# Kernel optimization log

Measured on AMD Instinct MI355X. Metric: run time of the kernel, lower is better.

Reference implementation:

```python
"""Hybrid parallel-head-group backbone block for a latent diffusion / flow-matching generator.

Each layer: adaLN modulation -> RMSNorm -> one combined input projection whose columns feed three head groups
(multi-head latent attention with 2-D axial rotary key, 2-D neighbourhood attention with relative position bias,
Fourier token mixing) -> concatenation -> one output projection -> gated residual; then adaLN -> RMSNorm -> gated
MLP with centred depthwise convolution -> gated residual. Context tokens are an un-noised prefix processed by the
same weights (modulated by c_ctx), reading only context tokens; latent tokens read latent + context tokens.

Inputs: x (BATCH, SEQ, D_MODEL), c (BATCH, D_MODEL), ctx (BATCH, CTX_LEN, D_MODEL), c_ctx (D_MODEL,),
per-layer weights stacked on a leading DEPTH axis, g_final (D_MODEL,).
Output: latent stream (BATCH, SEQ, D_MODEL).
"""
import jax, jax.numpy as jnp
from jax import lax
import numpy as np

D_MODEL = 2048
BATCH = 4
SEQ = 4096
DEPTH = 2

GRID_W = 64
CTX_LEN = 256
EPS = 1e-6

MLA_HEADS = 8
MLA_NOPE = 128
MLA_ROPE = 64
MLA_V = 128
MLA_Q_RANK = 512
MLA_KV_RANK = 512
MLA_SCALE = (MLA_NOPE + MLA_ROPE) ** -0.5
ROPE_BASE = 10000.0

NA_HEADS = 4
NA_HEAD_DIM = 128
NA_KH = 8
NA_KW = 16
NA_SCALE = NA_HEAD_DIM ** -0.5

FN_GROUPS = 4
FN_CH = 128

MLA_WIDTH = MLA_HEADS * MLA_V
NA_WIDTH = NA_HEADS * NA_HEAD_DIM
FN_WIDTH = FN_GROUPS * FN_CH
MIX_WIDTH = MLA_WIDTH + NA_WIDTH + FN_WIDTH
IN_SPLITS = (MLA_Q_RANK, MLA_KV_RANK, MLA_ROPE, NA_WIDTH, NA_WIDTH, NA_WIDTH, FN_WIDTH)
IN_COLS = sum(IN_SPLITS)

D_FF = 5632
CONV_W = 3
Q_BLOCK = 128


def rmsnorm(x, g):
    xf = x.astype(jnp.float32)
    y = xf * lax.rsqrt(jnp.mean(xf * xf, axis=-1, keepdims=True) + EPS)
    return (y * g.astype(jnp.float32)).astype(x.dtype)


def split_columns(u):
    offs = np.cumsum(IN_SPLITS)[:-1].tolist()
    return jnp.split(u, offs, axis=-1)


def axial_angles(rows, cols):
    n = MLA_ROPE // 4
    freqs = ROPE_BASE ** (-jnp.arange(n, dtype=jnp.float32) / n)
    ang_r = rows.astype(jnp.float32)[:, None, None] * freqs
    ang_c = cols.astype(jnp.float32)[:, None, None] * freqs
    return ang_r, ang_c


def rotate(x, ang):
    n = x.shape[-1] // 2
    x1, x2 = x[..., :n], x[..., n:]
    cos, sin = jnp.cos(ang).astype(x.dtype), jnp.sin(ang).astype(x.dtype)
    return jnp.concatenate([x1 * cos - x2 * sin, x2 * cos + x1 * sin], axis=-1)


def axial_rope(x, ang_r, ang_c):
    h = x.shape[-1] // 2
    return jnp.concatenate([rotate(x[..., :h], ang_r), rotate(x[..., h:], ang_c)], axis=-1)


def mla_qkv(c_q, c_kv, k_r, g_q, w_uq, g_kv, w_ukv, angles):
    B, L, _ = c_q.shape
    q = (rmsnorm(c_q, g_q) @ w_uq).reshape(B, L, MLA_HEADS, MLA_NOPE + MLA_ROPE)
    kv = (rmsnorm(c_kv, g_kv) @ w_ukv).reshape(B, L, MLA_HEADS, MLA_NOPE + MLA_V)
    q_nope, q_rope = q[..., :MLA_NOPE], q[..., MLA_NOPE:]
    k_nope, v = kv[..., :MLA_NOPE], kv[..., MLA_NOPE:]
    k_rope = k_r[:, :, None, :]
    if angles is not None:
        q_rope = axial_rope(q_rope, *angles)
        k_rope = axial_rope(k_rope, *angles)
    q = jnp.concatenate([q_nope, q_rope], axis=-1)
    k = jnp.concatenate([k_nope, jnp.broadcast_to(k_rope, (B, L, MLA_HEADS, MLA_ROPE))], axis=-1)
    return q, k, v


def blocked_attention(q, k, v, scale):
    B, L, H, dq = q.shape
    dv = v.shape[-1]
    nb = L // Q_BLOCK
    qb = q.reshape(B, nb, Q_BLOCK, H, dq).transpose(1, 0, 2, 3, 4)

    def one_block(qi):
        s = jnp.einsum('bqhd,bkhd->bhqk', qi, k, preferred_element_type=jnp.float32) * scale
        p = jax.nn.softmax(s, axis=-1).astype(v.dtype)
        return jnp.einsum('bhqk,bkhd->bqhd', p, v)

    o = lax.map(one_block, qb)
    return o.transpose(1, 0, 2, 3, 4).reshape(B, L, H * dv)


def neighborhood_attention(q, k, v, k_ctx, v_ctx, rpb):
    B, S, H, d = q.shape
    rows = S // GRID_W
    kh = min(NA_KH, rows)
    qg = q.reshape(B, rows, GRID_W, H, d)
    kg = k.reshape(B, rows, GRID_W, H, d)
    vg = v.reshape(B, rows, GRID_W, H, d)
    w_idx = jnp.arange(GRID_W)
    col_start = jnp.clip(w_idx - NA_KW // 2, 0, GRID_W - NA_KW)
    col_idx = col_start[:, None] + jnp.arange(NA_KW)
    rel_col = col_idx - w_idx[:, None] + (NA_KW - 1)
    nwin = kh * NA_KW

    def one_row(r):
        rs = jnp.clip(r - kh // 2, 0, rows - kh)
        q_r = lax.dynamic_index_in_dim(qg, r, axis=1, keepdims=False)
        k_rows = lax.dynamic_slice_in_dim(kg, rs, kh, axis=1)
        v_rows = lax.dynamic_slice_in_dim(vg, rs, kh, axis=1)
        k_win = k_rows[:, :, col_idx]
        v_win = v_rows[:, :, col_idx]
        rel_row = rs + jnp.arange(kh) - r + (NA_KH - 1)
        bias = rpb[:, rel_row[None, :, None], rel_col[:, None, :]]
        s_win = jnp.einsum('bwhd,bawjhd->bhwaj', q_r, k_win, preferred_element_type=jnp.float32) * NA_SCALE
        s_win = s_win + bias.astype(jnp.float32)
        s_ctx = jnp.einsum('bwhd,bchd->bhwc', q_r, k_ctx, preferred_element_type=jnp.float32) * NA_SCALE
        s = jnp.concatenate([s_win.reshape(B, H, GRID_W, nwin), s_ctx], axis=-1)
        p = jax.nn.softmax(s, axis=-1).astype(v.dtype)
        p_win = p[..., :nwin].reshape(B, H, GRID_W, kh, NA_KW)
        p_ctx = p[..., nwin:]
        return (jnp.einsum('bhwaj,bawjhd->bwhd', p_win, v_win)
                + jnp.einsum('bhwc,bchd->bwhd', p_ctx, v_ctx))

    o = lax.map(one_row, jnp.arange(rows))
    return o.transpose(1, 0, 2, 3, 4).reshape(B, S, H * d)


def fourier_mix(f, w_fnet):
    B, L, _ = f.shape
    fg = f.reshape(B, L, FN_GROUPS, FN_CH).astype(jnp.float32)
    spec = jnp.fft.fft2(fg, axes=(1, 3), norm='ortho').real.astype(f.dtype)
    return jnp.einsum('blgc,gcd->blgd', spec, w_fnet).reshape(B, L, FN_WIDTH)


def conv_ffn(h, w_up, conv_w, conv_b, w_down):
    L = h.shape[1]
    u = h @ w_up
    up = jnp.pad(u, ((0, 0), (CONV_W // 2, CONV_W // 2), (0, 0)))
    u = sum(up[:, j:j + L] * conv_w[j] for j in range(CONV_W)) + conv_b
    gate, val = jnp.split(u, 2, axis=-1)
    return (jax.nn.silu(gate) * val) @ w_down


def heads(t, n_heads):
    B, L, _ = t.shape
    return t.reshape(B, L, n_heads, -1)


def setup_inputs(seed: int = 0) -> dict:
    key = jax.random.key(seed)
    ks = jax.random.split(key, 24)
    D = D_MODEL

    def nrm(k, shape, scale):
        return jax.random.normal(k, shape, jnp.float32) * scale

    return {
        'x': nrm(ks[0], (BATCH, SEQ, D), 1.0),
        'c': nrm(ks[1], (BATCH, D), 1.0),
        'ctx': nrm(ks[2], (BATCH, CTX_LEN, D), 1.0),
        'c_ctx': nrm(ks[3], (D,), 1.0),
        'w_mod': nrm(ks[4], (DEPTH, D, 6 * D), D ** -0.5),
        'b_mod': nrm(ks[5], (DEPTH, 6 * D), 0.02),
        'g_attn': 1.0 + nrm(ks[6], (DEPTH, D), 0.02),
        'g_ffn': 1.0 + nrm(ks[7], (DEPTH, D), 0.02),
        'w_in': nrm(ks[8], (DEPTH, D, IN_COLS), D ** -0.5),
        'g_q': 1.0 + nrm(ks[9], (DEPTH, MLA_Q_RANK), 0.02),
        'w_uq': nrm(ks[10], (DEPTH, MLA_Q_RANK, MLA_HEADS * (MLA_NOPE + MLA_ROPE)), MLA_Q_RANK ** -0.5),
        'g_kv': 1.0 + nrm(ks[11], (DEPTH, MLA_KV_RANK), 0.02),
        'w_ukv': nrm(ks[12], (DEPTH, MLA_KV_RANK, MLA_HEADS * (MLA_NOPE + MLA_V)), MLA_KV_RANK ** -0.5),
        'na_rpb': nrm(ks[13], (DEPTH, NA_HEADS, 2 * NA_KH - 1, 2 * NA_KW - 1), 0.1),
        'w_fnet': nrm(ks[14], (DEPTH, FN_GROUPS, FN_CH, FN_CH), FN_CH ** -0.5),
        'w_out': nrm(ks[15], (DEPTH, MIX_WIDTH, D), MIX_WIDTH ** -0.5),
        'w_up': nrm(ks[16], (DEPTH, D, 2 * D_FF), D ** -0.5),
        'conv_w': nrm(ks[17], (DEPTH, CONV_W, 2 * D_FF), CONV_W ** -0.5),
        'conv_b': nrm(ks[18], (DEPTH, 2 * D_FF), 0.02),
        'w_down': nrm(ks[19], (DEPTH, D_FF, D), D_FF ** -0.5),
        'g_final': 1.0 + nrm(ks[20], (D,), 0.02),
    }


def reference(x, c, ctx, c_ctx, w_mod, b_mod, g_attn, g_ffn, w_in, g_q, w_uq, g_kv, w_ukv,
              na_rpb, w_fnet, w_out, w_up, conv_w, conv_b, w_down, g_final):
    S = x.shape[1]
    pos = jnp.arange(S)
    angles = axial_angles(pos // GRID_W, pos % GRID_W)
    xc = ctx
    mod_in = jax.nn.silu(c)
    modc_in = jax.nn.silu(c_ctx)

    for l in range(DEPTH):
        ctx_out = l < DEPTH - 1
        sh1, sc1, gt1, sh2, sc2, gt2 = jnp.split((mod_in @ w_mod[l] + b_mod[l])[:, None, :], 6, axis=-1)
        csh1, csc1, cgt1, csh2, csc2, cgt2 = jnp.split(modc_in @ w_mod[l] + b_mod[l], 6, axis=-1)

        h = rmsnorm(x, g_attn[l]) * (1 + sc1) + sh1
        hc = rmsnorm(xc, g_attn[l]) * (1 + csc1) + csh1
        cq, ckv, kr, qn, kn, vn, f = split_columns(h @ w_in[l])
        cq_c, ckv_c, kr_c, qn_c, kn_c, vn_c, f_c = split_columns(hc @ w_in[l])

        q_m, k_m, v_m = mla_qkv(cq, ckv, kr, g_q[l], w_uq[l], g_kv[l], w_ukv[l], angles)
        q_mc, k_mc, v_mc = mla_qkv(cq_c, ckv_c, kr_c, g_q[l], w_uq[l], g_kv[l], w_ukv[l], None)
        o_mla = blocked_attention(q_m, jnp.concatenate([k_m, k_mc], axis=1),
                                  jnp.concatenate([v_m, v_mc], axis=1), MLA_SCALE)
        kn_c, vn_c = heads(kn_c, NA_HEADS), heads(vn_c, NA_HEADS)
        o_na = neighborhood_attention(heads(qn, NA_HEADS), heads(kn, NA_HEADS), heads(vn, NA_HEADS),
                                      kn_c, vn_c, na_rpb[l])
        o_fn = fourier_mix(f, w_fnet[l])
        x = x + gt1 * (jnp.concatenate([o_mla, o_na, o_fn], axis=-1) @ w_out[l])

        if ctx_out:
            o_mla_c = blocked_attention(q_mc, k_mc, v_mc, MLA_SCALE)
            o_na_c = blocked_attention(heads(qn_c, NA_HEADS), kn_c, vn_c, NA_SCALE)
            o_fn_c = fourier_mix(f_c, w_fnet[l])
            xc = xc + cgt1 * (jnp.concatenate([o_mla_c, o_na_c, o_fn_c], axis=-1) @ w_out[l])

        h2 = rmsnorm(x, g_ffn[l]) * (1 + sc2) + sh2
        x = x + gt2 * conv_ffn(h2, w_up[l], conv_w[l], conv_b[l], w_down[l])
        if ctx_out:
            h2c = rmsnorm(xc, g_ffn[l]) * (1 + csc2) + csh2
            xc = xc + cgt2 * conv_ffn(h2c, w_up[l], conv_w[l], conv_b[l], w_down[l])

    return rmsnorm(x, g_final)
```

## Files before the change

kernel.hip:

```cpp
#include <hip/hip_runtime.h>
#include <hip/hip_cooperative_groups.h>
#include <cstdio>
namespace cg = cooperative_groups;

#define LAS __attribute__((address_space(3)))
#define GAS __attribute__((address_space(1)))
template <class T> __device__ __forceinline__ T* as_global(T* p) { return p; }
#define DI __device__ __forceinline__
typedef unsigned short bf16_t;
typedef short bf16x8 __attribute__((ext_vector_type(8)));
typedef short s16x4 __attribute__((ext_vector_type(4)));
typedef float f32x4 __attribute__((ext_vector_type(4)));
typedef float f32x2 __attribute__((ext_vector_type(2)));
typedef float f32x16 __attribute__((ext_vector_type(16)));
typedef unsigned u32x4 __attribute__((ext_vector_type(4)));
typedef unsigned u32x2 __attribute__((ext_vector_type(2)));
typedef __bf16 bfv2 __attribute__((ext_vector_type(2)));

constexpr int D = 2048, NB = 4, SEQ = 4096, CTXL = 256, ML = NB * SEQ, MC = NB * CTXL, MT = ML + MC;
constexpr int INC = 3136, UC = 3328;
constexpr int U_CQ = 0, U_CKV = 512, U_QN = 1024, U_KN = 1536, U_VN = 2048, U_F = 2560, U_KR = 3072;
constexpr int DFF = 5632, KEYS = SEQ + CTXL;
constexpr size_t DO_DFT = 0, DO_DFTC = (size_t)4096 * 4096, DO_FF = DO_DFTC + 256 * 512;
static_assert((DO_FF + (size_t)(ML + MC) * 1024) * 2 <= (size_t)ML * 2048 * 4, "d_out scratch");
// ... 25 lines not shown
constexpr size_t WS_KN = WS_Q + al((size_t)MT * 1536 * 2);
constexpr size_t WS_VT = WS_KN + al((size_t)MT * 1024 * 2);
constexpr size_t WS_VNT = WS_VT + al((size_t)32 * 128 * KEYS * 2);
constexpr size_t WS_YT = WS_VNT + al((size_t)16 * 128 * KEYS * 2);
constexpr size_t WS_END = WS_YT + al((size_t)2048 * 8192 * 2);
constexpr size_t WS_ACT = WS_U;
static_assert(WS_ACT + (size_t)MT * DFF * 2 <= WS_END, "ACT alias");
static_assert((size_t)4096 * 8192 * 2 <= H_ROWS * D * 2, "DFT alias");
static_assert(WS_END <= (size_t)805306368, "workspace");

struct Params { const float* in[21]; float* out; unsigned char* ws; };

DI unsigned pk2(float a, float b) { f32x2 v = {a, b}; bfv2 r = __builtin_convertvector(v, bfv2); return __builtin_bit_cast(unsigned, r); }
DI bf16_t f2bf(float a) { return (bf16_t)(pk2(a, 0.f) & 0xffffu); }
DI float shx(float v, int m, int lane) { return __builtin_bit_cast(float, __builtin_amdgcn_ds_bpermute((lane ^ m) << 2, __builtin_bit_cast(int, v))); }
DI float sq4(f32x4 v) { return (v[0] * v[0] + v[1] * v[1]) + (v[2] * v[2] + v[3] * v[3]); }
DI u32x4 pk8(f32x4 a, f32x4 b) { u32x4 w; w.x = pk2(a[0], a[1]); w.y = pk2(a[2], a[3]); w.z = pk2(b[0], b[1]); w.w = pk2(b[2], b[3]); return w; }

namespace pg8 {
constexpr int BM = 256, BK = 64, HALF = 128, HTB = HALF * BK * 2, STAGE_BYTES = 8 * HTB;
DI int lds_byte(int r, int c) { const int st = (r >> 4) * 2 + (c >> 5), rr = r & 15, cc = c & 31, ob = rr * 64 + cc * 2; return st * 1024 + (ob ^ (((ob >> 9) & 1) << 5)); }
DI void stage_rc(int b, int& R, int& C) { const int st = b / 1024, sb = b % 1024, swz = sb ^ (((sb >> 9) & 1) << 5); R = (st >> 1) * 16 + swz / 64; C = (st & 1) * 32 + (swz % 64) / 2; }
DI int perm32(int rho) { const int n = rho >> 4, i = rho & 15; return 8 * (i >> 2) + 4 * n + (i & 3); }
struct Unit { int pm, pn; };
struct Gemm { const bf16_t* A; const bf16_t* Bt; int lda, ldb, K; int conv; };

struct Sched {
    int nM, nN, cnt, G, c, i0, start;
    DI void init(int nM_, int nN_, int G_, int c_, int start_) { nM = nM_; nN = nN_; cnt = nM * nN; G = G_; c = c_; start = start_;
        i0 = (start_ > c_) ? (start_ - c_ + G_ - 1) / G_ : 0; }
    DI bool next(int i, Unit& u) const {
        const long L = (long)(i0 + i) * G + c - start; if (L >= cnt) return false;
        const int w = (int)L, nig = 8 * nN, gid = w / nig, fm = gid * 8, gsz = (nM - fm) < 8 ? (nM - fm) : 8;
        u.pm = fm + ((w % nig) % gsz); u.pn = (w % nig) / gsz; return true;
    }
};
struct OneUnit { Unit u; bool has; DI bool next(int i, Unit& o) const { o = u; return has && i == 0; } };

template <class Epi, class SchedT>
DI void gemm_phase(LAS unsigned char* lds, const Gemm g, const SchedT& S, const Epi& E) {
    int tid = threadIdx.x; asm volatile("" : "+v"(tid));
    const int wid = __builtin_amdgcn_readfirstlane(tid >> 6), lane = tid & 63, wr = wid >> 2, wc = wid & 3, fr = lane & 15, fq = lane >> 4;
    const int K = g.K, nt = K / BK;
    unsigned voffA[2], voffB[2];
    auto mk_voff = [&]() { int t2 = threadIdx.x; asm volatile("" : "+v"(t2));
#pragma unroll
        for (int i = 0; i < 2; ++i) { int R, C; stage_rc(t2 * 16 + i * 8192, R, C); const int Rb = Epi::PERM ? ((R & ~31) + perm32(R & 31)) : R;
            const int Ra = g.conv ? ((R >> 6) * 62 + (R & 63)) : R;
            voffA[i] = (unsigned)(Ra * g.lda + C) * 2u; voffB[i] = (unsigned)(Rb * g.ldb + C) * 2u; } };
// ... 15 lines not shown
#define PG8_WAIT_L(n) asm volatile("s_waitcnt lgkmcnt(" #n ")" ::: "memory")
#define PG8_BAR __builtin_amdgcn_s_barrier()
#define PG8_SCHED __builtin_amdgcn_sched_barrier(0)
    Unit cur, nxt; int ui = 0;
    if (!S.next(0, cur)) return;
    f32x4 acc[2][2][4][2];
#pragma unroll
    for (int a = 0; a < 2; ++a)
#pragma unroll
        for (int b = 0; b < 2; ++b)
#pragma unroll
            for (int m = 0; m < 4; ++m)
#pragma unroll
                for (int n = 0; n < 2; ++n) acc[a][b][m][n] = (f32x4){0.f, 0.f, 0.f, 0.f};
    bf16x8 At[4][2], B0[2][2], B1[2][2];
    const char* cA = (const char*)g.A + (size_t)cur.pm * tstepA; const char* cB = (const char*)g.Bt + (size_t)cur.pn * tstepB;
    PG8_STAGE(PG8_SB(0, 0), cB, voffB); PG8_STAGE(PG8_SA(0, 0), cA, voffA); PG8_STAGE(PG8_SB(0, 1), cB + hstepB, voffB); PG8_STAGE(PG8_SA(0, 1), cA + hstepA, voffA);
    if (wr == 1) PG8_BAR;
    PG8_WAIT_V(4); PG8_BAR;
    PG8_STAGE(PG8_SB(1, 0), cB + kstep, voffB); PG8_STAGE(PG8_SA(1, 0), cA + kstep, voffA); PG8_STAGE(PG8_SB(1, 1), cB + hstepB + kstep, voffB);
    PG8_WAIT_V(6); PG8_BAR;
    for (;;) {
        const bool has_next = S.next(ui + 1, nxt);
        const char* nA = has_next ? (const char*)g.A + (size_t)nxt.pm * tstepA : cA; const char* nB = has_next ? (const char*)g.Bt + (size_t)nxt.pn * tstepB : cB;
        for (int t = 0; t < nt; t += 2) {
            const bool last = (t == nt - 2);
            const char* a1 = cA + (size_t)(t + 1) * kstep;
            const char* a2 = last ? nA : cA + (size_t)(t + 2) * kstep; const char* b2 = last ? nB : cB + (size_t)(t + 2) * kstep;
            const char* a3 = a2 + kstep; const char* b3 = b2 + kstep;
            PG8_LDB(B0, 0, 0); PG8_SCHED; PG8_LDA(At, 0, 0); PG8_STAGE(PG8_SA(1, 1), a1 + hstepA, voffA);
            PG8_WAIT_L(8); PG8_BAR; PG8_WAIT_L(0); PG8_MMA(0, 0, At, B0); PG8_BAR; PG8_SCHED;
            PG8_LDB(B1, 0, 1); PG8_STAGE(PG8_SB(0, 0), b2, voffB);
            PG8_BAR; PG8_WAIT_L(0); PG8_MMA(0, 1, At, B1); PG8_BAR;
            PG8_LDA(At, 0, 1); PG8_STAGE(PG8_SA(0, 0), a2, voffA);
            PG8_BAR; PG8_WAIT_L(0); PG8_MMA(1, 0, At, B0); PG8_BAR; PG8_SCHED;
            PG8_STAGE(PG8_SB(0, 1), b2 + hstepB, voffB);
            PG8_WAIT_V(6); PG8_BAR; PG8_MMA(1, 1, At, B1); PG8_BAR;
            PG8_LDB(B0, 1, 0); PG8_SCHED; PG8_LDA(At, 1, 0); PG8_STAGE(PG8_SA(0, 1), a2 + hstepA, voffA);
            PG8_WAIT_L(8); PG8_BAR; PG8_WAIT_L(0); PG8_MMA(0, 0, At, B0); PG8_BAR; PG8_SCHED;
// ... 46 lines not shown
        const float p0 = shx(v0[j], 32, lane), p1 = shx(v1[j], 32, lane);
        const f32x2 c0 = t[j], c1 = t[4 + j];
        v0[j] = v0[j] * c0.x + sgn * p0 * c0.y; v1[j] = v1[j] * c1.x + sgn * p1 * c1.y;
    }
}

struct EpiU {
    static constexpr bool PERM = true;
    bf16_t* U; float* ssq; bf16_t* VnT; const f32x2* rope; float qscale; bf16_t* FF;
    DI void operator()(AccRef acc, const Unit& u, int wr, int wc, int fr, int fq) const {
        const int pn = u.pn, rowb = u.pm * 256 + wr * 64 + fr;
        if (pn == 10 || pn == 11) {
#pragma unroll
            for (int ai = 0; ai < 2; ++ai)
#pragma unroll
                for (int m = 0; m < 4; ++m) { const int row = rowb + ai * 128 + m * 16; const int mrow = (row & ~4095) | ((4096 - (row & 4095)) & 4095);
#pragma unroll
                    for (int bj = 0; bj < 2; ++bj) { const int c = 256 * (pn - 10) + 128 * bj + 32 * wc + 8 * fq; const u32x4 w = pk8(acc[ai][bj][m][0], acc[ai][bj][m][1]);
                        *(u32x4*)(FF + (size_t)row * 1024 + c) = w;
                        if (row < ML) *(u32x4*)(FF + (size_t)mrow * 1024 + 512 + c) = w; } }
            return;
        }
        if (pn == 8 || pn == 9) {
#pragma unroll
            for (int ai = 0; ai < 2; ++ai)
#pragma unroll
                for (int m = 0; m < 4; ++m) { int b, key; row_bk(rowb + ai * 128 + m * 16, b, key);
#pragma unroll
                    for (int bj = 0; bj < 2; ++bj) { const int hn = 2 * (pn - 8) + bj;
#pragma unroll
                        for (int n = 0; n < 2; ++n) { bf16_t* dst = VnT + ((size_t)((b * 4 + hn) * 128 + 32 * wc + 8 * fq + 4 * n)) * KEYS + key;
#pragma unroll
                            for (int j = 0; j < 4; ++j) dst[(size_t)j * KEYS] = f2bf(acc[ai][bj][m][n][j]); } } }
            return;
        }
// ... 57 lines not shown
            for (int m = 0; m < 4; ++m) { const int d = 64 * wr + 16 * m + fr;
#pragma unroll
                for (int bj = 0; bj < 2; ++bj) { const int tok = tok_base + 256 * u.pn + 128 * bj + 32 * wc + 8 * fq; const u32x4 w = pk8(acc[ai][bj][m][0], acc[ai][bj][m][1]);
                    if (tok < ML) { const int b = tok >> 12, l = tok & 4095; bf16_t* rowp = YT + ((size_t)((b * 4 + g) * 128 + d)) * 4096;
                        if (l < 2048) {
                            if (ai == 0) *(u32x4*)(rowp + l) = w;
                            else if (l != 0) *(u32x4*)(rowp + 2048 + l) = w;
                            else { bf16_t* q = rowp + 2048; q[1] = (bf16_t)(w.x >> 16); q[2] = (bf16_t)w.y; q[3] = (bf16_t)(w.y >> 16); q[4] = (bf16_t)w.z; q[5] = (bf16_t)(w.z >> 16); q[6] = (bf16_t)w.w; q[7] = (bf16_t)(w.w >> 16); }
                        } else if (l == 2048 && ai == 0) rowp[2048] = (bf16_t)w.x;
                    } else { const int tc = tok - ML, b = tc >> 8, l = tc & 255; *(u32x4*)(YTc + ((size_t)((b * 4 + g) * 128 + d)) * 512 + ai * 256 + l) = w; } } }
    }
};
struct SchedY {
    int G, c, i0, start;
    DI void init(int G_, int c_, int start_) { G = G_; c = c_; start = start_; i0 = (start_ > c_) ? (start_ - c_ + G_ - 1) / G_ : 0; }
    DI bool next(int i, Unit& u) const { const int L = (i0 + i) * G + c - start; if (L >= 144) return false; const int bt = L >> 2; u.pm = L & 3; u.pn = (bt / 9) * 16 + (bt % 9); return true; }
};
struct EpiF {
    static constexpr bool PERM = true;
    bf16_t* CAT; int ctx;
    DI void operator()(AccRef acc, const Unit& u, int wr, int wc, int fr, int fq) const {
        const int b = u.pn >> 1;
#pragma unroll
        for (int ai = 0; ai < 2; ++ai)
#pragma unroll
            for (int m = 0; m < 4; ++m) { const int lp = u.pm * 256 + 128 * ai + 64 * wr + 16 * m + fr; const int row = ctx ? (ML + b * 256 + lp) : (b * 4096 + lp);
#pragma unroll
                for (int bj = 0; bj < 2; ++bj) { const int g = 2 * (u.pn & 1) + bj;
                    *(u32x4*)(CAT + (size_t)row * D + 1536 + g * 128 + 32 * wc + 8 * fq) = pk8(acc[ai][bj][m][0], acc[ai][bj][m][1]); } }
    }
};
struct EpiRes {
    static constexpr bool PERM = false;
    const float* xl; const float* xc; float* out; const float* gate;
    DI void operator()(AccRef acc, const Unit& u, int wr, int wc, int fr, int fq) const {
        const int row0 = u.pm * 256; const int midx = row0 < ML ? (row0 >> 12) : 4;
        const float* src = row0 < ML ? xl : (xc - (size_t)ML * D);
        const float* gp = gate + (size_t)midx * 12288;
        const int col0 = u.pn * 256 + wc * 32 + 4 * fq;
        f32x4 gv[2][2];
#pragma unroll
        for (int bj = 0; bj < 2; ++bj)
#pragma unroll
            for (int n = 0; n < 2; ++n) gv[bj][n] = *(const f32x4*)(gp + col0 + bj * 128 + n * 16);
#pragma unroll
        for (int ai = 0; ai < 2; ++ai)
#pragma unroll
            for (int m = 0; m < 4; ++m) { const size_t off = (size_t)(row0 + wr * 64 + fr + ai * 128 + m * 16) * D + col0;
#pragma unroll
                for (int bj = 0; bj < 2; ++bj)
#pragma unroll
                    for (int n = 0; n < 2; ++n) { const f32x4 xv = *(const f32x4*)(src + off + bj * 128 + n * 16);
                        *(f32x4*)(out + off + bj * 128 + n * 16) = xv + gv[bj][n] * acc[ai][bj][m][n]; }
                asm volatile("" ::: "memory"); }
    }
};
DI float dpp_ror1(float v) { return __builtin_bit_cast(float, __builtin_amdgcn_update_dpp(0, __builtin_bit_cast(int, v), 0x121, 0xf, 0xf, false)); }
DI float dpp_ror15(float v) { return __builtin_bit_cast(float, __builtin_amdgcn_update_dpp(0, __builtin_bit_cast(int, v), 0x12f, 0xf, 0xf, false)); }
struct EpiConv {
    static constexpr bool PERM = true;
    bf16_t* ACT; const float* cw; const float* cb; int Mq;
    DI void operator()(AccRef acc, const Unit& u, int wr, int wc, int fr, int fq) const {
#pragma unroll
        for (int n = 0; n < 2; ++n) {
            const int cg_ = 128 * u.pn + 32 * wc + 8 * fq + 4 * n;
#pragma unroll
            for (int ai = 0; ai < 2; ++ai) {
                const int tok0 = 248 * u.pm - 1 + 62 * (2 * ai + wr);
                f32x4 o[4];
// ... 68 lines not shown
    for (int i = F.tid; i < 4096; i += NT) { f32x2 v; v.x = cospif((float)i / 2048.f); v.y = sinpif((float)i / 2048.f); t4096[i] = v; }
    __syncthreads();
    f32x2* rope = (f32x2*)(F.ws + WS_ROPE);
    for (int i = gt; i < 1024; i += gn) { const int pos = i >> 4, k = i & 15; const float fr = powf(10000.f, -(float)k / 16.f); const float a = (float)pos * fr; f32x2 v; v.x = cosf(a); v.y = sinf(a); rope[i] = v; }
    if (gt < 32) ((unsigned*)(F.ws + WS_CTR))[gt] = 0u;
    if (F.tid == 0) *(float**)(F.ws + WS_CTR + 128) = F.outp();
    bf16_t* dc = (bf16_t*)F.outp() + DO_DFTC;
    for (int i = gt; i < 256 * 512; i += gn) { const int lp = i >> 9, cc = i & 511, part = cc >> 8, l = cc & 255; const f32x2 t = t4096[((lp * l) & 255) * 16];
        dc[i] = f2bf((part ? -t.y : t.x) * (1.f / 16.f)); }
    bf16_t* wc = (bf16_t*)(F.ws + WS_WC); const float* wf = F.inp(14);
    for (int i = gt; i < 2 * 4 * 2 * 128 * 128; i += gn) {
        const int d = i & 127, cch = (i >> 7) & 127, part = (i >> 14) & 1, g = (i >> 15) & 3, l = i >> 17;
        const float* wp = wf + ((size_t)(l * 4 + g) * 128) * 128 + d; float sacc = 0.f;
        for (int c2 = 0; c2 < 128; ++c2) { const f32x2 t = t4096[((cch * c2) & 127) * 32]; sacc += (part ? t.y : t.x) * wp[(size_t)c2 * 128]; }
        sacc *= 0.08838834764831845f;
        bf16_t* row = wc + ((size_t)l * 1024 + (g * 2 + part) * 128 + d) * 1024;
#pragma unroll
        for (int g2 = 0; g2 < 4; ++g2) { row[g2 * 128 + cch] = (g2 == g) ? f2bf(sacc) : (bf16_t)0; row[512 + g2 * 128 + cch] = (g2 == g) ? f2bf(part ? -sacc : sacc) : (bf16_t)0; }
    }
    bf16_t* dft = (bf16_t*)F.outp() + DO_DFT;
    for (int ch = gt; ch < 4096 * 512; ch += gn) { const int lp = ch >> 9, k0 = (ch & 511) * 8; f32x4 a, b;
#pragma unroll
        for (int j = 0; j < 8; ++j) { const int k = k0 + j; const f32x2 t = t4096[(lp * (k & 2047) + (k == 2048 ? lp * 2048 : 0)) & 4095];
            const float v = (k <= 2048 ? t.x : -t.y) * ((k == 0 || k == 2048) ? (1.f / 128.f) : (1.f / 64.f));
            if (j < 4) a[j] = v; else b[j - 4] = v; }
        *(u32x4*)(dft + (size_t)lp * 4096 + k0) = pk8(a, b); }
    __syncthreads();
}
struct CvDesc { const float* src; const float* kscale; bf16_t* dst; int K, Nsrc, Ndst, mapid, ntiles; };
DI int cv_map(int mapid, int n) {
    if (mapid == 1) return n < 1024 ? n : (n < 3072 ? n + 64 : (n < 3136 ? n - 2048 : -1));
    if (mapid == 2) { const int which = n >> 10, h = (n >> 7) & 7, j = n & 127; return h * 256 + which * 128 + j; }
    if (mapid == 3) { const int pn = n >> 8, bj = (n >> 7) & 1, q = n & 127; return bj * DFF + pn * 128 + q; }
// ... 39 lines not shown
            for (int p = 0; p < 2; ++p) { const int kk = p * 32 + (F.tid >> 4); LAS float* q = tb + h * (64 * 65) + kk * 65 + (F.tid & 15) * 4;
                q[0] = r[h * 2 + p][0]; q[1] = r[h * 2 + p][1]; q[2] = r[h * 2 + p][2]; q[3] = r[h * 2 + p][3]; }
        __syncthreads();
        const CvTile nxt = cv_tile(F, t + F.G);
        if (nxt.ok) cv_load(F, nxt, r);
#pragma unroll
        for (int h = 0; h < 2; ++h) { const int n = F.tid >> 3, kc = F.tid & 7; const LAS float* q = tb + h * (64 * 65) + n; f32x4 a, b;
#pragma unroll
            for (int j = 0; j < 4; ++j) { a[j] = q[(kc * 8 + j) * 65]; b[j] = q[(kc * 8 + 4 + j) * 65]; }
            *(u32x4*)(cur.dst + (size_t)(cur.n0 + h * 64 + n) * cur.K + cur.k0 + kc * 8) = pk8(a, b); }
        buf ^= 1; t += F.G; cur = nxt;
    }
    __syncthreads();
}

DI void norm_phase(const Frame& F, const float* xl, const float* xc, int M, const float* g, const float* modl, int sh_off, int sc_off, bf16_t* H, float* outf) {
    const int gw = F.vcu * 8 + F.wave, nw = F.G * 8;
    for (int row = gw; row < M; row += nw) {
        const float* xr = row < ML ? xl + (size_t)row * D : xc + (size_t)(row - ML) * D;
        f32x4 v[8]; float ss = 0.f;
#pragma unroll
        for (int i = 0; i < 4; ++i) { v[2 * i] = *(const f32x4*)(xr + i * 512 + F.lane * 8); v[2 * i + 1] = *(const f32x4*)(xr + i * 512 + F.lane * 8 + 4); ss += sq4(v[2 * i]) + sq4(v[2 * i + 1]); }
#pragma unroll
        for (int o = 32; o >= 1; o >>= 1) ss += shx(ss, o, F.lane);
        const float rs = __builtin_amdgcn_rsqf(ss * (1.f / 2048.f) + EPS);
        const int midx = row < ML ? (row >> 12) : 4;
#pragma unroll
        for (int i = 0; i < 4; ++i) { const int col = i * 512 + F.lane * 8;
            const f32x4 g0 = *(const f32x4*)(g + col), g1 = *(const f32x4*)(g + col + 4);
            if (outf) { *(f32x4*)(outf + (size_t)row * D + col) = v[2 * i] * rs * g0; *(f32x4*)(outf + (size_t)row * D + col + 4) = v[2 * i + 1] * rs * g1; }
            else { const float* mp = modl + (size_t)midx * 12288 + col;
                const f32x4 s0 = *(const f32x4*)(mp + sc_off), s1 = *(const f32x4*)(mp + sc_off + 4), h0 = *(const f32x4*)(mp + sh_off), h1 = *(const f32x4*)(mp + sh_off + 4);
                *(u32x4*)(H + (size_t)row * D + col) = pk8(v[2 * i] * rs * g0 * (1.f + s0) + h0, v[2 * i + 1] * rs * g1 * (1.f + s1) + h1); } }
    }
}

struct AttnItem {
// ... 181 lines not shown
            attn_item<128>(F, it, rpb);
        }
    }
}

#ifndef PHMASK
#define PHMASK 0x7ff
#endif
#define PH(k) (((PHMASK) >> (k)) & 1)
#ifndef DUPMASK
#define DUPMASK 0x000
#endif
#define REP(k) for (int rep_ = 0, nrep_ = F.nrep((DUPMASK >> (k)) & 1); rep_ < nrep_; ++rep_)
#define Hbuf ((bf16_t*)(F.ws + WS_H))
#define H (Hbuf + D)
#define X ((float*)(F.ws + WS_X))
#define U ((bf16_t*)(F.ws + WS_U))
#define SSQ ((float*)(F.ws + WS_SSQ))
#define CAT ((bf16_t*)(F.ws + WS_CAT))
#define mod ((const float*)(F.ws + WS_MOD))
#define rope ((const f32x2*)(F.ws + WS_ROPE))
#define GSYNC() do { grid.sync(); F.refresh(); } while (0)
DI void layer_body(Frame& F, cg::grid_group& grid, const int l) {
        const int Mq = l == 0 ? MT : ML;
#define modl (mod + (size_t)l * 5 * 12288)
#define xl (l == 0 ? F.inp(0) : (const float*)X)
#define xc (l == 0 ? F.inp(2) : (const float*)(X + (size_t)ML * D))
        REP(1) {
        if (PH(1)) norm_phase(F, xl, xc, MT, F.inp(6) + l * D, modl, 0, 2048, H, nullptr);
        GSYNC(); }
        REP(2) {
        { pg8::Gemm g{H, (const bf16_t*)(F.ws + WS_WIN) + (size_t)l * UC * D, D, D, D, 0};
          pg8::Sched S; S.init(MT / 256, UC / 256, F.G, F.vcu, 0);
          EpiU E{U, SSQ, (bf16_t*)(F.ws + WS_VNT), rope, 0.08838834764831845f * LOG2E, (bf16_t*)F.outp() + DO_FF};
          if (PH(2)) pg8::gemm_phase(F.lds, g, S, E); }
        GSYNC(); }
        REP(3) {
        { int start = 0;
          { pg8::Gemm g{U + U_CQ, (const bf16_t*)(F.ws + WS_WUQ) + (size_t)l * 1536 * 512, UC, 512, 512, 0};
            pg8::Sched S; S.init(Mq / 256, 6, F.G, F.vcu, start); start += (Mq / 256) * 6;
            EpiQ E{(bf16_t*)(F.ws + WS_Q), SSQ, rope, 0.07216878364870323f * LOG2E};
            if (PH(3)) pg8::gemm_phase(F.lds, g, S, E); }
          { pg8::Gemm g{U + U_CKV, (const bf16_t*)(F.ws + WS_WUKV) + (size_t)l * 2048 * 512, UC, 512, 512, 0};
            pg8::Sched S; S.init(MT / 256, 8, F.G, F.vcu, start); start += (MT / 256) * 8;
            EpiKV E{(bf16_t*)(F.ws + WS_KN), (bf16_t*)(F.ws + WS_VT), SSQ};
            if (PH(4)) pg8::gemm_phase(F.lds, g, S, E); }
          { pg8::Gemm g{(const bf16_t*)(F.ws + WS_WC) + (size_t)l * 1024 * 1024, (const bf16_t*)F.outp() + DO_FF, 1024, 1024, 1024, 0};
            SchedY S; S.init(F.G, F.vcu, start); start += 144;
            EpiY E{(bf16_t*)(F.ws + WS_YT), (bf16_t*)(F.ws + WS_YTC), 0};
            if (PH(5)) pg8::gemm_phase(F.lds, g, S, E); }
          if (l == 0) { pg8::Gemm g{(const bf16_t*)(F.ws + WS_WC) + (size_t)l * 1024 * 1024, (const bf16_t*)F.outp() + DO_FF + (size_t)ML * 1024, 1024, 1024, 512, 0};
            pg8::Sched S; S.init(4, MC / 256, F.G, F.vcu, start);
            EpiY E{(bf16_t*)(F.ws + WS_YT), (bf16_t*)(F.ws + WS_YTC), ML};
            if (PH(5)) pg8::gemm_phase(F.lds, g, S, E); } }
        GSYNC(); }
        REP(7) {
        if (F.vcu < 128 || (l == 0 && F.vcu < 136)) {
            const bool cx = F.vcu >= 128; const int ld = cx ? 512 : 4096;
            long zo = 0; asm volatile("" : "+s"(zo)); const bf16_t* dftp = (const bf16_t*)F.P.out + zo;
            pg8::Gemm g{dftp + (cx ? DO_DFTC : DO_DFT), (const bf16_t*)(F.ws + (cx ? WS_YTC : WS_YT)), ld, ld, ld, 0};
            pg8::OneUnit S; S.u.pm = cx ? 0 : (F.vcu & 15); S.u.pn = cx ? (F.vcu - 128) : (F.vcu >> 4); S.has = true;
            EpiF E{CAT, cx ? 1 : 0}; if (PH(6)) pg8::gemm_phase(F.lds, g, S, E); }
        if (PH(7)) mixer_attention(F, l, l + 2 * rep_);
        GSYNC(); }
        REP(8) {
        { pg8::Gemm g{CAT, (const bf16_t*)(F.ws + WS_WOUT) + (size_t)l * D * D, D, D, D, 0};
          pg8::Sched S; S.init(Mq / 256, 8, F.G, F.vcu, 0);
          EpiRes E{xl, xc, X, modl + 4096};
          if (PH(8)) pg8::gemm_phase(F.lds, g, S, E); }
        GSYNC(); }
        REP(4) {
        if (PH(1)) norm_phase(F, X, X + (size_t)ML * D, Mq, F.inp(7) + l * D, modl, 6144, 8192, H, nullptr);
        GSYNC(); }
        REP(10) {
        { pg8::Gemm g{Hbuf, (const bf16_t*)(F.ws + WS_WUP) + (size_t)l * 2 * DFF * D, D, D, D, 1};
          pg8::Sched S; S.init((Mq + 247) / 248, 44, F.G, F.vcu, 0);
          EpiConv E{(bf16_t*)(F.ws + WS_ACT), F.inp(17) + (size_t)l * 3 * 2 * DFF, F.inp(18) + (size_t)l * 2 * DFF, Mq};
          if (PH(10)) pg8::gemm_phase(F.lds, g, S, E); }
        GSYNC(); }
        { pg8::Gemm g{(const bf16_t*)(F.ws + WS_ACT), (const bf16_t*)(F.ws + WS_WDN) + (size_t)l * D * DFF, DFF, DFF, DFF, 0};
          pg8::Sched S; S.init(Mq / 256, 8, F.G, F.vcu, 0);
          EpiRes E{X, X + (size_t)ML * D, X, modl + 10240};
          if (PH(9)) pg8::gemm_phase(F.lds, g, S, E); }
        GSYNC();

}

__global__ void __launch_bounds__(NT) fwd_megakernel(Params p) {
    extern __shared__ __attribute__((aligned(16))) unsigned char lds_raw[];
    cg::grid_group grid = cg::this_grid();
    const int tid_ = threadIdx.x, G_ = gridDim.x, bx_ = blockIdx.x;
    Frame F{(LAS unsigned char*)lds_raw, lds_raw, tid_, tid_ & 63, __builtin_amdgcn_readfirstlane(tid_ >> 6), G_, (G_ % 8 == 0) ? (bx_ % 8) * (G_ / 8) + bx_ / 8 : bx_, p, p.ws};
    REP(0) { if (PH(0)) { p_mod(F);
    p_tables(F);
    p_convert(F); }
    GSYNC(); }

    for (int l = 0; l < 2; ++l) layer_body(F, grid, l);
    if (PH(1)) norm_phase(F, X, X, ML, F.inp(20), nullptr, 0, 0, nullptr, F.outp());
}
#undef Hbuf
#undef H
#undef X
#undef U
#undef SSQ
#undef CAT
#undef mod
#undef rope
#undef modl
#undef xl
#undef xc


extern "C" void kernel_launch(void* const* d_in, const int* in_sizes, int n_in, void* d_out, int out_size, void* d_ws, size_t ws_size, hipStream_t stream) {
    static int grid_blocks = 0;
    if (!grid_blocks) {
        int dev = 0, cus = 0, per_cu = 0;
        hipGetDevice(&dev);
        hipDeviceGetAttribute(&cus, hipDeviceAttributeMultiprocessorCount, dev);
        hipFuncSetAttribute((const void*)fwd_megakernel, hipFuncAttributeMaxDynamicSharedMemorySize, LDS_BYTES);
        hipOccupancyMaxActiveBlocksPerMultiprocessor(&per_cu, (const void*)fwd_megakernel, NT, LDS_BYTES);
        if (per_cu < 1) { fprintf(stderr, "occupancy query says %d blocks/CU\n", per_cu); per_cu = 1; }
        grid_blocks = cus;
        if (ws_size < WS_END) fprintf(stderr, "workspace too small: %zu < %zu\n", ws_size, (size_t)WS_END);
    }
    Params p{};
// ... 7 lines not shown
```

Measured before the change: 5.790 ms.

## Store residual stream in bf16 and compact Fourier weight GEMM K dimension

The residual stream X is now kept in bf16 rather than fp32. The residual epilogues and the RMSNorm phases read and write bf16, which halves the traffic spent on residual reads and writes. Separately, the block-diagonal Fourier channel weight matrix is compacted from K=1024 to K=256, with a per-unit K offset into B, so the zero blocks are no longer multiplied. The cost is lower precision in residual accumulation across layers, plus more complex indexing in the FF buffer layout.

```diff
diff --git a/kernel.hip b/kernel.hip
--- a/kernel.hip
+++ b/kernel.hip
@@ -63,6 +63,7 @@
 DI unsigned pk2(float a, float b) { f32x2 v = {a, b}; bfv2 r = __builtin_convertvector(v, bfv2); return __builtin_bit_cast(unsigned, r); }
 DI bf16_t f2bf(float a) { return (bf16_t)(pk2(a, 0.f) & 0xffffu); }
 DI float shx(float v, int m, int lane) { return __builtin_bit_cast(float, __builtin_amdgcn_ds_bpermute((lane ^ m) << 2, __builtin_bit_cast(int, v))); }
+DI f32x4 bf4(u32x2 w) { f32x4 r; r[0] = __builtin_bit_cast(float, w.x << 16); r[1] = __builtin_bit_cast(float, w.x & 0xffff0000u); r[2] = __builtin_bit_cast(float, w.y << 16); r[3] = __builtin_bit_cast(float, w.y & 0xffff0000u); return r; }
 DI float sq4(f32x4 v) { return (v[0] * v[0] + v[1] * v[1]) + (v[2] * v[2] + v[3] * v[3]); }
 DI u32x4 pk8(f32x4 a, f32x4 b) { u32x4 w; w.x = pk2(a[0], a[1]); w.y = pk2(a[2], a[3]); w.z = pk2(b[0], b[1]); w.w = pk2(b[2], b[3]); return w; }
 
@@ -71,17 +72,17 @@
 DI int lds_byte(int r, int c) { const int st = (r >> 4) * 2 + (c >> 5), rr = r & 15, cc = c & 31, ob = rr * 64 + cc * 2; return st * 1024 + (ob ^ (((ob >> 9) & 1) << 5)); }
 DI void stage_rc(int b, int& R, int& C) { const int st = b / 1024, sb = b % 1024, swz = sb ^ (((sb >> 9) & 1) << 5); R = (st >> 1) * 16 + swz / 64; C = (st & 1) * 32 + (swz % 64) / 2; }
 DI int perm32(int rho) { const int n = rho >> 4, i = rho & 15; return 8 * (i >> 2) + 4 * n + (i & 3); }
-struct Unit { int pm, pn; };
+struct Unit { int pm, pn, kob; };
 struct Gemm { const bf16_t* A; const bf16_t* Bt; int lda, ldb, K; int conv; };
 
 struct Sched {
-    int nM, nN, cnt, G, c, i0, start;
+    int nM, nN, cnt, G, c, i0, start, kobm = 0;
     DI void init(int nM_, int nN_, int G_, int c_, int start_) { nM = nM_; nN = nN_; cnt = nM * nN; G = G_; c = c_; start = start_;
         i0 = (start_ > c_) ? (start_ - c_ + G_ - 1) / G_ : 0; }
     DI bool next(int i, Unit& u) const {
         const long L = (long)(i0 + i) * G + c - start; if (L >= cnt) return false;
         const int w = (int)L, nig = 8 * nN, gid = w / nig, fm = gid * 8, gsz = (nM - fm) < 8 ? (nM - fm) : 8;
-        u.pm = fm + ((w % nig) % gsz); u.pn = (w % nig) / gsz; return true;
+        u.pm = fm + ((w % nig) % gsz); u.pn = (w % nig) / gsz; u.kob = kobm * u.pm; return true;
     }
 };
 struct OneUnit { Unit u; bool has; DI bool next(int i, Unit& o) const { o = u; return has && i == 0; } };
@@ -127,7 +128,7 @@
 #pragma unroll
                 for (int n = 0; n < 2; ++n) acc[a][b][m][n] = (f32x4){0.f, 0.f, 0.f, 0.f};
     bf16x8 At[4][2], B0[2][2], B1[2][2];
-    const char* cA = (const char*)g.A + (size_t)cur.pm * tstepA; const char* cB = (const char*)g.Bt + (size_t)cur.pn * tstepB;
+    const char* cA = (const char*)g.A + (size_t)cur.pm * tstepA; const char* cB = (const char*)g.Bt + (size_t)cur.pn * tstepB + (size_t)cur.kob * 2;
     PG8_STAGE(PG8_SB(0, 0), cB, voffB); PG8_STAGE(PG8_SA(0, 0), cA, voffA); PG8_STAGE(PG8_SB(0, 1), cB + hstepB, voffB); PG8_STAGE(PG8_SA(0, 1), cA + hstepA, voffA);
     if (wr == 1) PG8_BAR;
     PG8_WAIT_V(4); PG8_BAR;
@@ -135,7 +136,7 @@
     PG8_WAIT_V(6); PG8_BAR;
     for (;;) {
         const bool has_next = S.next(ui + 1, nxt);
-        const char* nA = has_next ? (const char*)g.A + (size_t)nxt.pm * tstepA : cA; const char* nB = has_next ? (const char*)g.Bt + (size_t)nxt.pn * tstepB : cB;
+        const char* nA = has_next ? (const char*)g.A + (size_t)nxt.pm * tstepA : cA; const char* nB = has_next ? (const char*)g.Bt + (size_t)nxt.pn * tstepB + (size_t)nxt.kob * 2 : cB;
         for (int t = 0; t < nt; t += 2) {
             const bool last = (t == nt - 2);
             const char* a1 = cA + (size_t)(t + 1) * kstep;
@@ -212,11 +213,11 @@
 #pragma unroll
             for (int ai = 0; ai < 2; ++ai)
 #pragma unroll
-                for (int m = 0; m < 4; ++m) { const int row = rowb + ai * 128 + m * 16; const int mrow = (row & ~4095) | ((4096 - (row & 4095)) & 4095);
-#pragma unroll
-                    for (int bj = 0; bj < 2; ++bj) { const int c = 256 * (pn - 10) + 128 * bj + 32 * wc + 8 * fq; const u32x4 w = pk8(acc[ai][bj][m][0], acc[ai][bj][m][1]);
+                for (int m = 0; m < 4; ++m) { const int row = rowb + ai * 128 + m * 16; const int mrow = row < ML ? ((row & ~4095) | ((4096 - (row & 4095)) & 4095)) : row;
+#pragma unroll
+                    for (int bj = 0; bj < 2; ++bj) { const int c = 256 * (2 * (pn - 10) + bj) + 32 * wc + 8 * fq; const u32x4 w = pk8(acc[ai][bj][m][0], acc[ai][bj][m][1]);
                         *(u32x4*)(FF + (size_t)row * 1024 + c) = w;
-                        if (row < ML) *(u32x4*)(FF + (size_t)mrow * 1024 + 512 + c) = w; } }
+                        *(u32x4*)(FF + (size_t)mrow * 1024 + 128 + c) = (row < ML) ? w : (u32x4){0u, 0u, 0u, 0u}; } }
             return;
         }
         if (pn == 8 || pn == 9) {
@@ -304,7 +305,7 @@
 struct SchedY {
     int G, c, i0, start;
     DI void init(int G_, int c_, int start_) { G = G_; c = c_; start = start_; i0 = (start_ > c_) ? (start_ - c_ + G_ - 1) / G_ : 0; }
-    DI bool next(int i, Unit& u) const { const int L = (i0 + i) * G + c - start; if (L >= 144) return false; const int bt = L >> 2; u.pm = L & 3; u.pn = (bt / 9) * 16 + (bt % 9); return true; }
+    DI bool next(int i, Unit& u) const { const int L = (i0 + i) * G + c - start; if (L >= 144) return false; const int bt = L >> 2; u.pm = L & 3; u.pn = (bt / 9) * 16 + (bt % 9); u.kob = 256 * u.pm; return true; }
 };
 struct EpiF {
     static constexpr bool PERM = true;
@@ -322,7 +323,7 @@
 };
 struct EpiRes {
     static constexpr bool PERM = false;
-    const float* xl; const float* xc; float* out; const float* gate;
+    const float* xl; const float* xc; const bf16_t* xb; bf16_t* out; const float* gate;
     DI void operator()(AccRef acc, const Unit& u, int wr, int wc, int fr, int fq) const {
         const int row0 = u.pm * 256; const int midx = row0 < ML ? (row0 >> 12) : 4;
         const float* src = row0 < ML ? xl : (xc - (size_t)ML * D);
@@ -333,16 +334,31 @@
         for (int bj = 0; bj < 2; ++bj)
 #pragma unroll
             for (int n = 0; n < 2; ++n) gv[bj][n] = *(const f32x4*)(gp + col0 + bj * 128 + n * 16);
-#pragma unroll
-        for (int ai = 0; ai < 2; ++ai)
-#pragma unroll
-            for (int m = 0; m < 4; ++m) { const size_t off = (size_t)(row0 + wr * 64 + fr + ai * 128 + m * 16) * D + col0;
-#pragma unroll
-                for (int bj = 0; bj < 2; ++bj)
-#pragma unroll
-                    for (int n = 0; n < 2; ++n) { const f32x4 xv = *(const f32x4*)(src + off + bj * 128 + n * 16);
-                        *(f32x4*)(out + off + bj * 128 + n * 16) = xv + gv[bj][n] * acc[ai][bj][m][n]; }
-                asm volatile("" ::: "memory"); }
+        if (xb) {
+#pragma unroll
+            for (int ai = 0; ai < 2; ++ai)
+#pragma unroll
+                for (int m = 0; m < 4; ++m) { const size_t off = (size_t)(row0 + wr * 64 + fr + ai * 128 + m * 16) * D + col0;
+#pragma unroll
+                    for (int bj = 0; bj < 2; ++bj)
+#pragma unroll
+                        for (int n = 0; n < 2; ++n) { const size_t o2 = off + bj * 128 + n * 16;
+                            const f32x4 r = bf4(*(const u32x2*)(xb + o2)) + gv[bj][n] * acc[ai][bj][m][n];
+                            u32x2 w; w.x = pk2(r[0], r[1]); w.y = pk2(r[2], r[3]); *(u32x2*)(out + o2) = w; }
+                    asm volatile("" ::: "memory"); }
+        } else {
+#pragma unroll
+            for (int ai = 0; ai < 2; ++ai)
+#pragma unroll
+                for (int m = 0; m < 4; ++m) { const size_t off = (size_t)(row0 + wr * 64 + fr + ai * 128 + m * 16) * D + col0;
+#pragma unroll
+                    for (int bj = 0; bj < 2; ++bj)
+#pragma unroll
+                        for (int n = 0; n < 2; ++n) { const size_t o2 = off + bj * 128 + n * 16;
+                            const f32x4 r = *(const f32x4*)(src + o2) + gv[bj][n] * acc[ai][bj][m][n];
+                            u32x2 w; w.x = pk2(r[0], r[1]); w.y = pk2(r[2], r[3]); *(u32x2*)(out + o2) = w; }
+                    asm volatile("" ::: "memory"); }
+        }
     }
 };
 DI float dpp_ror1(float v) { return __builtin_bit_cast(float, __builtin_amdgcn_update_dpp(0, __builtin_bit_cast(int, v), 0x121, 0xf, 0xf, false)); }
@@ -441,9 +457,8 @@
         const float* wp = wf + ((size_t)(l * 4 + g) * 128) * 128 + d; float sacc = 0.f;
         for (int c2 = 0; c2 < 128; ++c2) { const f32x2 t = t4096[((cch * c2) & 127) * 32]; sacc += (part ? t.y : t.x) * wp[(size_t)c2 * 128]; }
         sacc *= 0.08838834764831845f;
-        bf16_t* row = wc + ((size_t)l * 1024 + (g * 2 + part) * 128 + d) * 1024;
-#pragma unroll
-        for (int g2 = 0; g2 < 4; ++g2) { row[g2 * 128 + cch] = (g2 == g) ? f2bf(sacc) : (bf16_t)0; row[512 + g2 * 128 + cch] = (g2 == g) ? f2bf(part ? -sacc : sacc) : (bf16_t)0; }
+        bf16_t* row = wc + ((size_t)l * 1024 + (g * 2 + part) * 128 + d) * 256;
+        row[cch] = f2bf(sacc); row[128 + cch] = f2bf(part ? -sacc : sacc);
     }
     bf16_t* dft = (bf16_t*)F.outp() + DO_DFT;
     for (int ch = gt; ch < 4096 * 512; ch += gn) { const int lp = ch >> 9, k0 = (ch & 511) * 8; f32x4 a, b;
@@ -513,13 +528,16 @@
     __syncthreads();
 }
 
-DI void norm_phase(const Frame& F, const float* xl, const float* xc, int M, const float* g, const float* modl, int sh_off, int sc_off, bf16_t* H, float* outf) {
+DI void norm_phase(const Frame& F, const float* xl, const float* xc, const bf16_t* xb, int M, const float* g, const float* modl, int sh_off, int sc_off, bf16_t* H, float* outf) {
     const int gw = F.vcu * 8 + F.wave, nw = F.G * 8;
     for (int row = gw; row < M; row += nw) {
-        const float* xr = row < ML ? xl + (size_t)row * D : xc + (size_t)(row - ML) * D;
         f32x4 v[8]; float ss = 0.f;
-#pragma unroll
-        for (int i = 0; i < 4; ++i) { v[2 * i] = *(const f32x4*)(xr + i * 512 + F.lane * 8); v[2 * i + 1] = *(const f32x4*)(xr + i * 512 + F.lane * 8 + 4); ss += sq4(v[2 * i]) + sq4(v[2 * i + 1]); }
+        if (xb) {
+#pragma unroll
+            for (int i = 0; i < 4; ++i) { const u32x4 w = *(const u32x4*)(xb + (size_t)row * D + i * 512 + F.lane * 8); v[2 * i] = bf4((u32x2){w.x, w.y}); v[2 * i + 1] = bf4((u32x2){w.z, w.w}); ss += sq4(v[2 * i]) + sq4(v[2 * i + 1]); }
+        } else { const float* xr = row < ML ? xl + (size_t)row * D : xc + (size_t)(row - ML) * D;
+#pragma unroll
+            for (int i = 0; i < 4; ++i) { v[2 * i] = *(const f32x4*)(xr + i * 512 + F.lane * 8); v[2 * i + 1] = *(const f32x4*)(xr + i * 512 + F.lane * 8 + 4); ss += sq4(v[2 * i]) + sq4(v[2 * i + 1]); } }
 #pragma unroll
         for (int o = 32; o >= 1; o >>= 1) ss += shx(ss, o, F.lane);
         const float rs = __builtin_amdgcn_rsqf(ss * (1.f / 2048.f) + EPS);
@@ -731,7 +749,7 @@
 #define REP(k) for (int rep_ = 0, nrep_ = F.nrep((DUPMASK >> (k)) & 1); rep_ < nrep_; ++rep_)
 #define Hbuf ((bf16_t*)(F.ws + WS_H))
 #define H (Hbuf + D)
-#define X ((float*)(F.ws + WS_X))
+#define X ((bf16_t*)(F.ws + WS_X))
 #define U ((bf16_t*)(F.ws + WS_U))
 #define SSQ ((float*)(F.ws + WS_SSQ))
 #define CAT ((bf16_t*)(F.ws + WS_CAT))
@@ -741,10 +759,9 @@
 DI void layer_body(Frame& F, cg::grid_group& grid, const int l) {
         const int Mq = l == 0 ? MT : ML;
 #define modl (mod + (size_t)l * 5 * 12288)
-#define xl (l == 0 ? F.inp(0) : (const float*)X)
-#define xc (l == 0 ? F.inp(2) : (const float*)(X + (size_t)ML * D))
+#define xbl (l == 0 ? (const bf16_t*)nullptr : (const bf16_t*)X)
         REP(1) {
-        if (PH(1)) norm_phase(F, xl, xc, MT, F.inp(6) + l * D, modl, 0, 2048, H, nullptr);
+        if (PH(1)) norm_phase(F, F.inp(0), F.inp(2), xbl, MT, F.inp(6) + l * D, modl, 0, 2048, H, nullptr);
         GSYNC(); }
         REP(2) {
         { pg8::Gemm g{H, (const bf16_t*)(F.ws + WS_WIN) + (size_t)l * UC * D, D, D, D, 0};
@@ -762,12 +779,12 @@
             pg8::Sched S; S.init(MT / 256, 8, F.G, F.vcu, start); start += (MT / 256) * 8;
             EpiKV E{(bf16_t*)(F.ws + WS_KN), (bf16_t*)(F.ws + WS_VT), SSQ};
             if (PH(4)) pg8::gemm_phase(F.lds, g, S, E); }
-          { pg8::Gemm g{(const bf16_t*)(F.ws + WS_WC) + (size_t)l * 1024 * 1024, (const bf16_t*)F.outp() + DO_FF, 1024, 1024, 1024, 0};
+          { pg8::Gemm g{(const bf16_t*)(F.ws + WS_WC) + (size_t)l * 1024 * 256, (const bf16_t*)F.outp() + DO_FF, 256, 1024, 256, 0};
             SchedY S; S.init(F.G, F.vcu, start); start += 144;
             EpiY E{(bf16_t*)(F.ws + WS_YT), (bf16_t*)(F.ws + WS_YTC), 0};
             if (PH(5)) pg8::gemm_phase(F.lds, g, S, E); }
-          if (l == 0) { pg8::Gemm g{(const bf16_t*)(F.ws + WS_WC) + (size_t)l * 1024 * 1024, (const bf16_t*)F.outp() + DO_FF + (size_t)ML * 1024, 1024, 1024, 512, 0};
-            pg8::Sched S; S.init(4, MC / 256, F.G, F.vcu, start);
+          if (l == 0) { pg8::Gemm g{(const bf16_t*)(F.ws + WS_WC) + (size_t)l * 1024 * 256, (const bf16_t*)F.outp() + DO_FF + (size_t)ML * 1024, 256, 1024, 256, 0};
+            pg8::Sched S; S.init(4, MC / 256, F.G, F.vcu, start); S.kobm = 256;
             EpiY E{(bf16_t*)(F.ws + WS_YT), (bf16_t*)(F.ws + WS_YTC), ML};
             if (PH(5)) pg8::gemm_phase(F.lds, g, S, E); } }
         GSYNC(); }
@@ -776,18 +793,18 @@
             const bool cx = F.vcu >= 128; const int ld = cx ? 512 : 4096;
             long zo = 0; asm volatile("" : "+s"(zo)); const bf16_t* dftp = (const bf16_t*)F.P.out + zo;
             pg8::Gemm g{dftp + (cx ? DO_DFTC : DO_DFT), (const bf16_t*)(F.ws + (cx ? WS_YTC : WS_YT)), ld, ld, ld, 0};
-            pg8::OneUnit S; S.u.pm = cx ? 0 : (F.vcu & 15); S.u.pn = cx ? (F.vcu - 128) : (F.vcu >> 4); S.has = true;
+            pg8::OneUnit S; S.u.pm = cx ? 0 : (F.vcu & 15); S.u.pn = cx ? (F.vcu - 128) : (F.vcu >> 4); S.u.kob = 0; S.has = true;
             EpiF E{CAT, cx ? 1 : 0}; if (PH(6)) pg8::gemm_phase(F.lds, g, S, E); }
         if (PH(7)) mixer_attention(F, l, l + 2 * rep_);
         GSYNC(); }
         REP(8) {
         { pg8::Gemm g{CAT, (const bf16_t*)(F.ws + WS_WOUT) + (size_t)l * D * D, D, D, D, 0};
           pg8::Sched S; S.init(Mq / 256, 8, F.G, F.vcu, 0);
-          EpiRes E{xl, xc, X, modl + 4096};
+          EpiRes E{F.inp(0), F.inp(2), xbl, X, modl + 4096};
           if (PH(8)) pg8::gemm_phase(F.lds, g, S, E); }
         GSYNC(); }
         REP(4) {
-        if (PH(1)) norm_phase(F, X, X + (size_t)ML * D, Mq, F.inp(7) + l * D, modl, 6144, 8192, H, nullptr);
+        if (PH(1)) norm_phase(F, nullptr, nullptr, X, Mq, F.inp(7) + l * D, modl, 6144, 8192, H, nullptr);
         GSYNC(); }
         REP(10) {
         { pg8::Gemm g{Hbuf, (const bf16_t*)(F.ws + WS_WUP) + (size_t)l * 2 * DFF * D, D, D, D, 1};
@@ -797,7 +814,7 @@
         GSYNC(); }
         { pg8::Gemm g{(const bf16_t*)(F.ws + WS_ACT), (const bf16_t*)(F.ws + WS_WDN) + (size_t)l * D * DFF, DFF, DFF, DFF, 0};
           pg8::Sched S; S.init(Mq / 256, 8, F.G, F.vcu, 0);
-          EpiRes E{X, X + (size_t)ML * D, X, modl + 10240};
+          EpiRes E{nullptr, nullptr, X, X, modl + 10240};
           if (PH(9)) pg8::gemm_phase(F.lds, g, S, E); }
         GSYNC();
 
@@ -814,7 +831,7 @@
     GSYNC(); }
 
     for (int l = 0; l < 2; ++l) layer_body(F, grid, l);
-    if (PH(1)) norm_phase(F, X, X, ML, F.inp(20), nullptr, 0, 0, nullptr, F.outp());
+    if (PH(1)) norm_phase(F, nullptr, nullptr, X, ML, F.inp(20), nullptr, 0, 0, nullptr, F.outp());
 }
 #undef Hbuf
 #undef H
@@ -825,8 +842,7 @@
 #undef mod
 #undef rope
 #undef modl
-#undef xl
-#undef xc
+#undef xbl
 
 
 extern "C" void kernel_launch(void* const* d_in, const int* in_sizes, int n_in, void* d_out, int out_size, void* d_ws, size_t ws_size, hipStream_t stream) {
```

Result: no change. 5.710 ms (-1.4%).
